# Kernel optimization log

Measured on AMD Instinct MI355X. Metric: run time of the kernel, lower is better.

## Reference

```python
"""Hybrid bidirectional encoder trunk (DEPTH layers) applied to two request groups with the same weights.

Inputs:
  x_prompt   (BATCH, SEQ, D_MODEL)          x_sample   (DEC_BATCH, DEC_SEQ, D_MODEL)
  mem_prompt (BATCH, N_MEM, D_MODEL)        mem_sample (DEC_BATCH, N_MEM, D_MODEL)
  plus the shared parameter arrays.
Outputs: (y_prompt (BATCH, SEQ, D_MODEL), y_sample (DEC_BATCH, DEC_SEQ, D_MODEL)).

Even layers: [short gated conv | sliding-window GQA with sink | memory cross-attn] head groups.
Odd layers:  [axial-rotary GQA | differential attention | memory cross-attn] head groups.
Each layer: pre-RMSNorm -> one combined input projection (branch inputs + SiLU gate path)
-> branches -> concat -> * silu(gate) -> one output projection -> residual add.
"""
import math
import jax, jax.numpy as jnp
from jax import lax
import numpy as np

D_MODEL = 1024
BATCH = 8
SEQ = 8192
DEPTH = 4
DEC_BATCH = 8
DEC_SEQ = 4096

HEAD_DIM = 64
CONV_WIDTH = D_MODEL // 2
CONV_K = 3
SWA_HEADS = D_MODEL // 128
SWA_KV_HEADS = SWA_HEADS // 4
WINDOW = 128
AX_HEADS = D_MODEL // 128
AX_KV_HEADS = AX_HEADS // 4
DIFF_HEADS = D_MODEL // 256
MEM_HEADS = 4
N_MEM = 256
GRID_W = 64
Q_BLOCK = 128
ROPE_THETA = 10000.0
EPS = 1e-6
NEG = -1e30

SWA_Q = SWA_HEADS * HEAD_DIM
SWA_KV = SWA_KV_HEADS * HEAD_DIM
AX_Q = AX_HEADS * HEAD_DIM
AX_KV = AX_KV_HEADS * HEAD_DIM
DIFF_QK = 2 * DIFF_HEADS * HEAD_DIM
DIFF_V = DIFF_HEADS * 2 * HEAD_DIM
MEM_WIDTH = MEM_HEADS * HEAD_DIM
MIX_WIDTH = CONV_WIDTH + SWA_Q + MEM_WIDTH
EVEN_SPLITS = (CONV_WIDTH, CONV_WIDTH, CONV_WIDTH, SWA_Q, SWA_KV, SWA_KV, MEM_WIDTH, MIX_WIDTH)
ODD_SPLITS = (AX_Q, AX_KV, AX_KV, DIFF_QK, DIFF_QK, DIFF_V, MEM_WIDTH, MIX_WIDTH)
IN_WIDTH = sum(EVEN_SPLITS)
N_EVEN = (DEPTH + 1) // 2
N_ODD = DEPTH // 2


def rms_norm(x, g):
    xf = x.astype(jnp.float32)
    y = xf * lax.rsqrt(jnp.mean(xf * xf, axis=-1, keepdims=True) + EPS)
    return (y * g.astype(jnp.float32)).astype(x.dtype)


def heads(t, n):
    return t.reshape(t.shape[:-1] + (n, t.shape[-1] // n))


def split_cols(u, sizes):
    idx = [int(i) for i in np.cumsum(sizes)[:-1]]
    return jnp.split(u, idx, axis=-1)


def rope_angles(pos, dim):
    inv = ROPE_THETA ** (-jnp.arange(0, dim, 2, dtype=jnp.float32) / dim)
    return pos.astype(jnp.float32)[:, None] * inv[None, :]


def apply_rope(x, ang):
    cos = jnp.cos(ang)[None, :, None, :].astype(x.dtype)
    sin = jnp.sin(ang)[None, :, None, :].astype(x.dtype)
    x1, x2 = jnp.split(x, 2, axis=-1)
    return jnp.concatenate([x1 * cos - x2 * sin, x2 * cos + x1 * sin], axis=-1)


def axial_rope(x, row_ang, col_ang):
    half = HEAD_DIM // 2
    return jnp.concatenate([apply_rope(x[..., :half], row_ang),
                            apply_rope(x[..., half:], col_ang)], axis=-1)


def sweep_query_blocks(fn, q):
    b, s = q.shape[:2]
    nb = s // Q_BLOCK
    qb = jnp.moveaxis(q.reshape((b, nb, Q_BLOCK) + q.shape[2:]), 1, 0)
    out = jnp.moveaxis(lax.map(fn, qb), 0, 1)
    return out.reshape((b, s) + out.shape[3:])


def short_conv(gb, gc, hc, w):
    inner = gc * hc
    p = jnp.pad(inner, ((0, 0), (1, 1), (0, 0)))
    conv = p[:, :-2] * w[0] + p[:, 1:-1] * w[1] + p[:, 2:] * w[2]
    return gb * conv


def window_attention(q, k, v, sink):
    b, s, h, d = q.shape
    hkv = k.shape[2]
    g = h // hkv
    nb = s // WINDOW
    qb = q.reshape(b, nb, WINDOW, hkv, g, d)

    def band(t):
        tp = jnp.pad(t.reshape(b, nb, WINDOW, hkv, d), ((0, 0), (1, 1), (0, 0), (0, 0), (0, 0)))
        return jnp.concatenate([tp[:, :-2], tp[:, 1:-1], tp[:, 2:]], axis=2)

    kb, vb = band(k), band(v)
    sc = jnp.einsum('bnqkgd,bnjkd->bnkgqj', qb, kb, preferred_element_type=jnp.float32) * (d ** -0.5)
    blk = jnp.arange(nb)[:, None, None]
    qpos = blk * WINDOW + jnp.arange(WINDOW)[None, :, None]
    kpos = (blk - 1) * WINDOW + jnp.arange(3 * WINDOW)[None, None, :]
    mask = (jnp.abs(qpos - kpos) <= WINDOW) & (kpos >= 0) & (kpos < s)
    sc = jnp.where(mask[None, :, None, None], sc, NEG)
    sink_l = jnp.broadcast_to(sink.astype(jnp.float32).reshape(1, 1, hkv, g, 1, 1), sc.shape[:-1] + (1,))
    p = jax.nn.softmax(jnp.concatenate([sc, sink_l], axis=-1), axis=-1)[..., :-1]
    o = jnp.einsum('bnkgqj,bnjkd->bnqkgd', p.astype(v.dtype), vb)
    return o.reshape(b, s, h * d)


def dense_gqa(q, k, v):
    b, s, h, d = q.shape
    hkv = k.shape[2]
    g = h // hkv
    scale = d ** -0.5

    def block(qi):
        sc = jnp.einsum('bqkgd,bskd->bkgqs', qi, k, preferred_element_type=jnp.float32) * scale
        p = jax.nn.softmax(sc, axis=-1).astype(v.dtype)
        return jnp.einsum('bkgqs,bskd->bqkgd', p, v)

    o = sweep_query_blocks(block, q.reshape(b, s, hkv, g, d))
    return o.reshape(b, s, h * d)


def diff_attention(q, k, v, lam_vec, subln_g, layer):
    b, s, h2, d = q.shape
    h = h2 // 2
    lambda_init = 0.8 - 0.6 * math.exp(-0.3 * layer)
    lv = lam_vec.astype(jnp.float32)
    lam = jnp.exp(jnp.sum(lv[0] * lv[1])) - jnp.exp(jnp.sum(lv[2] * lv[3])) + lambda_init
    scale = d ** -0.5

    def block(qi):
        sc = jnp.einsum('bqhd,bshd->bhqs', qi, k, preferred_element_type=jnp.float32) * scale
        p = jax.nn.softmax(sc, axis=-1).reshape(b, h, 2, qi.shape[1], s)
        a = p[:, :, 0] - lam * p[:, :, 1]
        return jnp.einsum('bhqs,bshe->bqhe', a.astype(v.dtype), v)

    o = sweep_query_blocks(block, q)
    o = rms_norm(o, subln_g) * (1.0 - lambda_init)
    return o.reshape(b, s, h * 2 * d)


def memory_attention(q, mk, mv):
    b, s, hm, d = q.shape
    sc = jnp.einsum('bqhd,bmhd->bhqm', q, mk, preferred_element_type=jnp.float32) * (d ** -0.5)
    p = jax.nn.softmax(sc, axis=-1).astype(mv.dtype)
    return jnp.einsum('bhqm,bmhd->bqhd', p, mv).reshape(b, s, hm * d)


def trunk(x, mem, norm_g, w_in, w_out, mem_norm_g, w_mem_kv, mem_qk_g, conv_w, swa_qk_g,
          swa_sink, ax_qk_g, diff_qk_g, diff_lambda, diff_subln_g):
    b, s, _ = x.shape
    rows = s // GRID_W
    ang_1d = rope_angles(jnp.arange(s), HEAD_DIM)
    row_ang = rope_angles(jnp.repeat(jnp.arange(rows), GRID_W), HEAD_DIM // 2)
    col_ang = rope_angles(jnp.tile(jnp.arange(GRID_W), rows), HEAD_DIM // 2)
    for l in range(DEPTH):
        h = rms_norm(x, norm_g[l])
        u = h @ w_in[l]
        mkv = rms_norm(mem, mem_norm_g[l]) @ w_mem_kv[l]
        mk, mv = jnp.split(mkv, 2, axis=-1)
        mk = rms_norm(heads(mk, MEM_HEADS), mem_qk_g[l, 1])
        mv = heads(mv, MEM_HEADS)
        if l % 2 == 0:
            e = l // 2
            gb, gc, hc, q, k, v, mq, z = split_cols(u, EVEN_SPLITS)
            y1 = short_conv(gb, gc, hc, conv_w[e])
            q = apply_rope(rms_norm(heads(q, SWA_HEADS), swa_qk_g[e, 0]), ang_1d)
            k = apply_rope(rms_norm(heads(k, SWA_KV_HEADS), swa_qk_g[e, 1]), ang_1d)
            y2 = window_attention(q, k, heads(v, SWA_KV_HEADS), swa_sink[e])
        else:
            o = l // 2
            q, k, v, dq, dk, dv, mq, z = split_cols(u, ODD_SPLITS)
            q = axial_rope(rms_norm(heads(q, AX_HEADS), ax_qk_g[o, 0]), row_ang, col_ang)
            k = axial_rope(rms_norm(heads(k, AX_KV_HEADS), ax_qk_g[o, 1]), row_ang, col_ang)
            y1 = dense_gqa(q, k, heads(v, AX_KV_HEADS))
            dq = apply_rope(rms_norm(heads(dq, 2 * DIFF_HEADS), diff_qk_g[o, 0]), ang_1d)
            dk = apply_rope(rms_norm(heads(dk, 2 * DIFF_HEADS), diff_qk_g[o, 1]), ang_1d)
            y2 = diff_attention(dq, dk, heads(dv, DIFF_HEADS), diff_lambda[o], diff_subln_g[o], l)
        mq = rms_norm(heads(mq, MEM_HEADS), mem_qk_g[l, 0])
        ym = memory_attention(mq, mk, mv)
        y = jnp.concatenate([y1, y2, ym], axis=-1)
        x = x + (y * jax.nn.silu(z)) @ w_out[l]
    return x


def setup_inputs(seed: int = 0) -> dict:
    key = jax.random.key(seed)
    ks = jax.random.split(key, 18)
    f32 = jnp.float32
    nrm = lambda k, shp, sc: jax.random.normal(k, shp, f32) * sc
    gain = lambda k, shp: 1.0 + 0.02 * jax.random.normal(k, shp, f32)
    return {
        'x_prompt': nrm(ks[0], (BATCH, SEQ, D_MODEL), 1.0),
        'x_sample': nrm(ks[1], (DEC_BATCH, DEC_SEQ, D_MODEL), 1.0),
        'mem_prompt': nrm(ks[2], (BATCH, N_MEM, D_MODEL), 1.0),
        'mem_sample': nrm(ks[3], (DEC_BATCH, N_MEM, D_MODEL), 1.0),
        'norm_g': gain(ks[4], (DEPTH, D_MODEL)),
        'w_in': nrm(ks[5], (DEPTH, D_MODEL, IN_WIDTH), D_MODEL ** -0.5),
        'w_out': nrm(ks[6], (DEPTH, MIX_WIDTH, D_MODEL), MIX_WIDTH ** -0.5),
        'mem_norm_g': gain(ks[7], (DEPTH, D_MODEL)),
        'w_mem_kv': nrm(ks[8], (DEPTH, D_MODEL, 2 * MEM_WIDTH), D_MODEL ** -0.5),
        'mem_qk_g': gain(ks[9], (DEPTH, 2, HEAD_DIM)),
        'conv_w': nrm(ks[10], (N_EVEN, CONV_K, CONV_WIDTH), CONV_K ** -0.5),
        'swa_qk_g': gain(ks[11], (N_EVEN, 2, HEAD_DIM)),
        'swa_sink': nrm(ks[12], (N_EVEN, SWA_HEADS), 0.5),
        'ax_qk_g': gain(ks[13], (N_ODD, 2, HEAD_DIM)),
        'diff_qk_g': gain(ks[14], (N_ODD, 2, HEAD_DIM)),
        'diff_lambda': nrm(ks[15], (N_ODD, 4, HEAD_DIM), 0.1),
        'diff_subln_g': gain(ks[16], (N_ODD, 2 * HEAD_DIM)),
    }


def reference(x_prompt, x_sample, mem_prompt, mem_sample, norm_g, w_in, w_out, mem_norm_g,
              w_mem_kv, mem_qk_g, conv_w, swa_qk_g, swa_sink, ax_qk_g, diff_qk_g,
              diff_lambda, diff_subln_g):
    y_prompt = trunk(x_prompt, mem_prompt, norm_g, w_in, w_out, mem_norm_g, w_mem_kv, mem_qk_g,
                     conv_w, swa_qk_g, swa_sink, ax_qk_g, diff_qk_g, diff_lambda, diff_subln_g)
    y_sample = trunk(x_sample, mem_sample, norm_g, w_in, w_out, mem_norm_g, w_mem_kv, mem_qk_g,
                     conv_w, swa_qk_g, swa_sink, ax_qk_g, diff_qk_g, diff_lambda, diff_subln_g)
    return (y_prompt, y_sample)
```

## Files before the change

kernel.hip:

```cpp
#include <hip/hip_runtime.h>
#include <hip/hip_cooperative_groups.h>
#include <cstdint>
#include <cstdio>
namespace cg = cooperative_groups;

#ifndef MULTI_LAUNCH
#define MULTI_LAUNCH 0
#endif

#ifndef PROBE_ODD
#define PROBE_ODD 0
#endif
#ifndef PROBE_EVEN
#define PROBE_EVEN 0
#endif
#ifndef PROBE_GIN
#define PROBE_GIN 0
#endif
#define DI __device__ __forceinline__
#define LAS __attribute__((address_space(3)))
typedef unsigned short bf16_t;
typedef short bf16x8 __attribute__((ext_vector_type(8)));
typedef short s16x4 __attribute__((ext_vector_type(4)));
typedef float f32x16 __attribute__((ext_vector_type(16)));
typedef float f32x4 __attribute__((ext_vector_type(4)));
typedef unsigned u32x4 __attribute__((ext_vector_type(4)));
typedef unsigned u32x2 __attribute__((ext_vector_type(2)));

constexpr int NTOK = 98304, NTOKP = 65536, UW = 3840, DM = 1024, MIXW = 1280;
constexpr int NTHREADS = 512;
constexpr int AT = 256;
constexpr int LDS_BYTES = 131072 + 32768;
constexpr float EPSF = 1e-6f;
constexpr float LOG2E = 1.4426950408889634f;
constexpr int NPHASE = 16;

struct Params {
  const float *xp, *xs, *memp, *mems, *norm_g, *w_in, *w_out, *mem_norm_g, *w_mem_kv, *mem_qk_g, *conv_w, *swa_qk_g,
      *swa_sink, *ax_qk_g, *diff_qk_g, *diff_lambda, *diff_subln_g;
  float* out;
  bf16_t *u, *xb, *wt_in, *wt_out, *wt_mem, *memb, *memkv;
  float *rstd, *rstd_mem, *tab1c, *tab1s, *tabac, *tabas, *lam;
  int phase_lo, phase_hi, probe, pad_;
};

typedef __bf16 bf16x2_t __attribute__((ext_vector_type(2)));
typedef float f32x2 __attribute__((ext_vector_type(2)));
DI unsigned cvtpk(float lo, float hi) { f32x2 v = {lo, hi}; bf16x2_t b = __builtin_convertvector(v, bf16x2_t); return __builtin_bit_cast(unsigned, b); }
DI float bf2f(unsigned short b) { return __uint_as_float(((unsigned)b) << 16); }
DI float bflo(unsigned w) { return __uint_as_float(w << 16); }
DI float bfhi(unsigned w) { return __uint_as_float(w & 0xffff0000u); }
DI int ltid() { int t; asm volatile("v_mov_b32 %0, %1" : "=v"(t) : "v"(threadIdx.x)); return t; }
DI int crow(int i, int h) { return (i & 3) + 8 * (i >> 2) + 4 * h; }
DI float swapmax(float v) { auto rr = __builtin_amdgcn_permlane32_swap(__float_as_uint(v), __float_as_uint(v), false, false); return fmaxf(__uint_as_float(rr[0]), __uint_as_float(rr[1])); }
DI float swapsum(float v) { auto rr = __builtin_amdgcn_permlane32_swap(__float_as_uint(v), __float_as_uint(v), false, false); return __uint_as_float(rr[0]) + __uint_as_float(rr[1]); }
DI float shx(float v, int lane, int o) { return __int_as_float(__builtin_amdgcn_ds_bpermute(((lane ^ o) & 63) << 2, __float_as_int(v))); }
DI float silu(float z) { return z / (1.f + __expf(-z)); }
#define MFMA32(a, b, c) __builtin_amdgcn_mfma_f32_32x32x16_bf16((a), (b), (c), 0, 0, 0)

DI void tok_info(int t, int& S, int& seq0, int& pos, int& sq) {
  if (t < NTOKP) { S = 8192; seq0 = t & ~8191; pos = t & 8191; sq = t >> 13; }
  else { int tt = t - NTOKP; S = 4096; seq0 = NTOKP + (tt & ~4095); pos = tt & 4095; sq = 8 + (tt >> 12); }
}

DI void transpose_tile(char* lds, const float* src, const float* g, bf16_t* dst, int K, int N, int k0, int n0) {
  float* tile = (float*)lds;
  const int tid = ltid(), a = tid >> 6, b = tid & 63;
#pragma unroll 4
  for (int i = 0; i < 8; ++i) { int kk = i * 8 + a; float v = src[(size_t)(k0 + kk) * N + n0 + b]; if (g) v *= g[k0 + kk]; tile[kk * 65 + b] = v; }
  __syncthreads();
#pragma unroll 4
  for (int i = 0; i < 8; ++i) { int nn = i * 8 + a; float v = tile[b * 65 + nn]; dst[(size_t)(n0 + nn) * K + k0 + b] = (bf16_t)(cvtpk(v, v) & 0xffffu); }
  __syncthreads();
}

DI void norm_rows(const float* src, bf16_t* dst, float* rstd, int row_begin, int row_end, int gw, int nw) {
  const int lane = ltid() & 63;
  for (int row = row_begin + gw; row < row_end; row += nw) {
    const float* s = src + (size_t)(row - row_begin) * DM; bf16_t* d = dst + (size_t)row * DM;
    f32x4 v[4]; float ss = 0.f;
#pragma unroll
    for (int j = 0; j < 4; ++j) { v[j] = *(const f32x4*)(s + (lane + 64 * j) * 4); ss += v[j][0] * v[j][0] + v[j][1] * v[j][1] + v[j][2] * v[j][2] + v[j][3] * v[j][3]; }
#pragma unroll
    for (int o = 32; o > 0; o >>= 1) ss += shx(ss, lane, o);
    const float rs = rsqrtf(ss * (1.f / DM) + EPSF);
#pragma unroll
    for (int j = 0; j < 4; ++j) { u32x2 w; w.x = cvtpk(v[j][0] * rs, v[j][1] * rs); w.y = cvtpk(v[j][2] * rs, v[j][3] * rs); *(u32x2*)(d + (lane + 64 * j) * 4) = w; }
  }
}

DI void phase_prep(char* lds, const Params& p) {
  const int T_IN = 4 * 16 * 60, T_OUT = 4 * 20 * 16, T_MEM = 4 * 16 * 8;
  for (int t = blockIdx.x; t < T_IN + T_OUT + T_MEM; t += gridDim.x) {
    if (t < T_IN) { int l = t / 960, r = t % 960, kt = r / 60, nt = r % 60;
      transpose_tile(lds, p.w_in + (size_t)l * DM * UW, p.norm_g + l * DM, p.wt_in + (size_t)l * UW * DM, DM, UW, kt * 64, nt * 64); }
    else if (t < T_IN + T_OUT) { int tt = t - T_IN; int l = tt / 320, r = tt % 320, kt = r / 16, nt = r % 16;
      transpose_tile(lds, p.w_out + (size_t)l * MIXW * DM, nullptr, p.wt_out + (size_t)l * DM * MIXW, MIXW, DM, kt * 64, nt * 64); }
    else { int tt = t - T_IN - T_OUT; int l = tt / 128, r = tt % 128, kt = r / 8, nt = r % 8;
      transpose_tile(lds, p.w_mem_kv + (size_t)l * DM * 512, p.mem_norm_g + l * DM, p.wt_mem + (size_t)l * 512 * DM, DM, 512, kt * 64, nt * 64); }
  }
  const int gw = blockIdx.x * 8 + (ltid() >> 6), nw = gridDim.x * 8;
  norm_rows(p.memp, p.memb, p.rstd_mem, 0, 2048, gw, nw);
  norm_rows(p.mems, p.memb, p.rstd_mem, 2048, 4096, gw, nw);
  norm_rows(p.xp, p.xb, p.rstd, 0, NTOKP, gw, nw);
  norm_rows(p.xs, p.xb, p.rstd, NTOKP, NTOK, gw, nw);
  const int gt = blockIdx.x * NTHREADS + ltid(), nt_ = gridDim.x * NTHREADS;
  for (int i = gt; i < 8192 * 32; i += nt_) { int pos = i >> 5, f = i & 31; float inv = powf(10000.f, -(float)(2 * f) / 64.f); float ang = (float)pos * inv; p.tab1c[i] = cosf(ang); p.tab1s[i] = sinf(ang); }
  for (int i = gt; i < 128 * 16; i += nt_) { int pos = i >> 4, f = i & 15; float inv = powf(10000.f, -(float)(2 * f) / 32.f); float ang = (float)pos * inv; p.tabac[i] = cosf(ang); p.tabas[i] = sinf(ang); }
  if (blockIdx.x == 0 && ltid() < 64) {
    const int lane = ltid();
    for (int o = 0; o < 2; ++o) {
      const float* lv = p.diff_lambda + o * 256;
      float a = lv[lane] * lv[64 + lane], b = lv[128 + lane] * lv[192 + lane];
#pragma unroll
      for (int s = 32; s > 0; s >>= 1) { a += shx(a, lane, s); b += shx(b, lane, s); }
      float li = 0.8f - 0.6f * expf(-0.3f * (float)(2 * o + 1));
      if (lane == 0) { p.lam[o * 2] = expf(a) - expf(b) + li; p.lam[o * 2 + 1] = 1.f - li; }
      float g0 = fabsf(p.ax_qk_g[o * 128 + lane]), g1 = fabsf(p.ax_qk_g[o * 128 + 64 + lane]);
      float g2 = fabsf(p.diff_qk_g[o * 128 + lane]), g3 = fabsf(p.diff_qk_g[o * 128 + 64 + lane]);
#pragma unroll
      for (int s = 32; s > 0; s >>= 1) { g0 = fmaxf(g0, shx(g0, lane, s)); g1 = fmaxf(g1, shx(g1, lane, s)); g2 = fmaxf(g2, shx(g2, lane, s)); g3 = fmaxf(g3, shx(g3, lane, s)); }
      if (lane == 0) { p.lam[8 + o * 2] = 8.f * g0 * g1 * 1.02f * LOG2E; p.lam[8 + o * 2 + 1] = 8.f * g2 * g3 * 1.02f * LOG2E; }
    }
  }
}

struct GemmDesc { const bf16_t* A; const bf16_t* Bt; int lda, K, mtiles, ntiles, remap, seg2; };
enum { EPI_IN = 0, EPI_MEM = 1, EPI_OUT = 2 };

DI void head_store(f32x16 v0, f32x16 v1, float rs, int mode, const float* gain, const Params& p, int pos, bf16_t* obase, int ldo, char* stg_wg) {
  const int tid_ = ltid(), lane = tid_ & 63, r = lane & 31, h = lane >> 5;
  char* stg = stg_wg + (tid_ >> 6) * 4096;
  v0 *= rs; v1 *= rs;
  if (mode) {
    float ss = 0.f;
#pragma unroll
// ... 90 lines not shown
    const int qn = q + nbx; const bool has_next = qn < qtot;
    int mtn = mt, ntn = nt; if (has_next) G_TILE(qn, mtn, ntn);
    const bf16_t* Agn = g.A + (size_t)(mtn * 256 + srow) * g.lda + sch * 8;
    const bf16_t* Bgn = g.Bt + (size_t)(ntn * 256 + srow) * g.K + sch * 8;
    f32x16 acc[2][4];
#pragma unroll
    for (int a = 0; a < 2; ++a)
#pragma unroll
      for (int b = 0; b < 4; ++b)
#pragma unroll
        for (int i = 0; i < 16; ++i) acc[a][b][i] = 0.f;
    for (int kt = 0; kt < nk; kt += 2) {
      const bool last = kt + 2 >= nk;
      G_LOAD(Ag, Bg, kt + 1, ra0, rb0);
      __builtin_amdgcn_sched_barrier(0);
      G_COMPUTE(0);
      G_WRITE(1, ra0, rb0);
      __syncthreads();
      if (!last) G_LOAD(Ag, Bg, kt + 2, ra0, rb0); else if (has_next) G_LOAD(Agn, Bgn, 0, ra0, rb0);
      __builtin_amdgcn_sched_barrier(0);
      G_COMPUTE(1);
      if (!last || has_next) G_WRITE(0, ra0, rb0);
      __syncthreads();
    }
    const int n_w = nt * 256 + wn * 128;
    if (EPI == EPI_IN) {
#pragma unroll
      for (int hu = 0; hu < 2; ++hu) {
        const int n_h = n_w + 64 * hu; const float* gain; const int mode = in_mode(p, layer, n_h, gain);
#pragma unroll
        for (int mi = 0; mi < 2; ++mi) {
          const int t = mt * 256 + wm * 64 + mi * 32 + r;
          int S, seq0, pos, sq; tok_info(t, S, seq0, pos, sq);
          head_store(acc[mi][2 * hu], acc[mi][2 * hu + 1], 1.f, mode, gain, p, pos, p.u + (size_t)(t - r) * UW + n_h, UW, lds + 131072);
        }
      }
    } else if (EPI == EPI_MEM) {
#pragma unroll
      for (int hu = 0; hu < 2; ++hu) {
        const int n_h = n_w + 64 * hu, l = n_h >> 9, c = n_h & 511;
        const int mode = c < 256 ? 1 : 0; const float* gain = p.mem_qk_g + (l * 2 + 1) * 64;
#pragma unroll
        for (int mi = 0; mi < 2; ++mi) {
          const int row = mt * 256 + wm * 64 + mi * 32 + r;
          head_store(acc[mi][2 * hu], acc[mi][2 * hu + 1], 1.f, mode, gain, p, 0, p.memkv + (size_t)(row - r) * 2048 + n_h, 2048, lds + 131072);
        }
      }
    } else {
      const int tid_ = ltid(), lane = tid_ & 63, r = lane & 31, h = lane >> 5;
      char* stg = lds + 131072 + (tid_ >> 6) * 4096;
#pragma unroll
      for (int mi = 0; mi < 2; ++mi) {
        const int t0 = mt * 256 + wm * 64 + mi * 32;
        const float* xin0 = layer == 0 ? (t0 < NTOKP ? p.xp + (size_t)t0 * DM : p.xs + (size_t)(t0 - NTOKP) * DM) : p.out + (size_t)t0 * DM;
        float* xo0 = p.out + (size_t)t0 * DM;
#pragma unroll
        for (int ni = 0; ni < 4; ++ni) {
#pragma unroll
          for (int g4 = 0; g4 < 4; ++g4) {
            f32x4 v; v[0] = acc[mi][ni][4 * g4]; v[1] = acc[mi][ni][4 * g4 + 1]; v[2] = acc[mi][ni][4 * g4 + 2]; v[3] = acc[mi][ni][4 * g4 + 3];
            *(f32x4*)(stg + r * 128 + (((2 * g4 + h) ^ (r & 7)) << 4)) = v;
          }
#pragma unroll
          for (int j = 0; j < 4; ++j) {
            const int row = (lane >> 3) + 8 * j, ch = lane & 7;
            const f32x4 a = *(const f32x4*)(stg + row * 128 + ((ch ^ (row & 7)) << 4));
            const size_t off = (size_t)row * DM + n_w + ni * 32 + ch * 4;
            f32x4 xv = *(const f32x4*)(xin0 + off);
            xv += a;
            *(f32x4*)(xo0 + off) = xv;
          }
        }
      }
    }
    if (!has_next) break;
    q = qn; mt = mtn; nt = ntn; Ag = Agn; Bg = Bgn;
  }
#undef G_TILE
#undef G_LOAD
#undef G_WRITE
#undef G_COMPUTE
}

enum { AM_PLAIN = 0, AM_SWA = 1, AM_DIFF = 2 };
struct AttnJob {
  const bf16_t* q;
  const bf16_t* k[2];
  const bf16_t* v;
  int ldk, ldv;
  int tile_lo, tile_hi;
  float m_init, l_init;
  int qpos0;
  bf16_t* o;
  const bf16_t* z;
  float lam, oscale;
  const float* subg;
  int dry;
};

template <int DV, int MODE>
DI void attn_finalize(char* lds, const AttnJob& J, f32x16 (&O)[DV / 32], const float lt, const int wid, const int r, const int h) {
  constexpr int NDV = DV / 32;
  const float inv = 1.f / lt;
// ... 52 lines not shown
  const int tid_wg = ltid(), tid = tid_wg & (AT - 1), lane = tid & 63, wid = tid >> 6, r = lane & 31, h = lane >> 5;
  char* lds = lds_wg + GRP * 65536;
  const int kstream = (NK == 2) ? (wid & 1) : 0;
  bf16x8 qf[4];
  const bf16_t* qrow = J.q + (size_t)r * UW + 8 * h;
#pragma unroll
  for (int ds = 0; ds < 4; ++ds) qf[ds] = *(const bf16x8*)(qrow + 16 * ds);
  f32x16 O[NDV];
#pragma unroll
  for (int d = 0; d < NDV; ++d)
#pragma unroll
    for (int i = 0; i < 16; ++i) O[d][i] = 0.f;
  float m = J.m_init, l = (h == 0) ? J.l_init : 0.f;
  f32x16 Osum;
#pragma unroll
  for (int i = 0; i < 16; ++i) Osum[i] = 0.f;
  const bf16x8 ones = {0x3F80, 0x3F80, 0x3F80, 0x3F80, 0x3F80, 0x3F80, 0x3F80, 0x3F80};
  const int ksrow = tid >> 3, ksch = tid & 7;
  const int kpi = (ksrow & ~12) | ((ksrow & 4) << 1) | ((ksrow & 8) >> 1);
  const int ksoff = kpi * 128 + ((ksch ^ ((kpi >> 1) & 7)) << 4);
  constexpr int VCH = DV / 8;
  constexpr int VI = (64 * VCH) / AT;
  const int vkey0 = tid / VCH, vc8 = (tid % VCH) * 8;
  u32x4 rk0[NK][2], rv0[VI], rk1[NK][2], rv1[VI];
#define A_LOAD(t, rk, rv) do { const size_t kb_ = (size_t)(t) * 64; \
    _Pragma("unroll") for (int s = 0; s < NK; ++s) _Pragma("unroll") for (int i = 0; i < 2; ++i) rk[s][i] = *(const u32x4*)(J.k[s] + (kb_ + ksrow + 32 * i) * J.ldk + ksch * 8); \
    _Pragma("unroll") for (int i = 0; i < VI; ++i) rv[i] = *(const u32x4*)(J.v + (kb_ + vkey0 + (AT / VCH) * i) * J.ldv + vc8); } while (0)
#define A_WRITE(st, rk, rv) do { char* b_ = lds + (st) * 32768; \
    _Pragma("unroll") for (int s = 0; s < NK; ++s) _Pragma("unroll") for (int i = 0; i < 2; ++i) *(u32x4*)(b_ + s * 8192 + i * 4096 + ksoff) = rk[s][i]; \
    _Pragma("unroll") for (int i = 0; i < VI; ++i) { const int key_ = vkey0 + (AT / VCH) * i; \
      *(u32x4*)(b_ + NK * 8192 + ((key_ >> 3) * NDV + (vc8 >> 5)) * 512 + (key_ & 7) * 64 + (vc8 & 31) * 2) = rv[i]; } } while (0)
  const int nt = J.tile_hi - J.tile_lo;
  constexpr bool DEEP2 = FIXM || MODE != AM_DIFF;
  A_LOAD(J.tile_lo, rk0, rv0); A_WRITE(0, rk0, rv0); if (DEEP2) A_LOAD(J.tile_lo + 1, rk1, rv1); __syncthreads();
  const int i16 = lane & 15;
  const int vrd = h * NDV * 512 + (i16 >> 2) * 64 + (((lane >> 4) & 1) * 16 + (i16 & 3) * 4) * 2;
  auto compute = [&](const int stage, const int tile) __attribute__((always_inline)) {
    bool active = true;
    if (MODE == AM_SWA) { const int k0 = tile * 64; active = !(k0 > J.qpos0 + 31 + 128 || k0 + 63 < J.qpos0 - 128); }
    if (active) {
      const char* Kl = lds + stage * 32768 + kstream * 8192 + r * 128;
      f32x16 sA, sB;
#pragma unroll
      for (int i = 0; i < 16; ++i) { sA[i] = 0.f; sB[i] = 0.f; }
      if (NDV == 2) {
        bf16x8 ka[4], kb[4];
#pragma unroll
        for (int ds = 0; ds < 4; ++ds) { const int co = ((2 * ds + h) ^ ((r >> 1) & 7)) << 4; ka[ds] = *(const bf16x8*)(Kl + co); kb[ds] = *(const bf16x8*)(Kl + 4096 + co); }
#pragma unroll
        for (int ds = 0; ds < 4; ++ds) { sA = MFMA32(ka[ds], qf[ds], sA); sB = MFMA32(kb[ds], qf[ds], sB); }
        __builtin_amdgcn_sched_group_barrier(0x100, 4, 0); __builtin_amdgcn_sched_group_barrier(0x008, 2, 0);
        __builtin_amdgcn_sched_group_barrier(0x100, 2, 0); __builtin_amdgcn_sched_group_barrier(0x008, 2, 0);
        __builtin_amdgcn_sched_group_barrier(0x100, 2, 0); __builtin_amdgcn_sched_group_barrier(0x008, 4, 0);
      } else {
#pragma unroll
        for (int ds = 0; ds < 4; ++ds) {
          const int co = ((2 * ds + h) ^ ((r >> 1) & 7)) << 4;
          const bf16x8 ka = *(const bf16x8*)(Kl + co), kb = *(const bf16x8*)(Kl + 4096 + co);
          sA = MFMA32(ka, qf[ds], sA); sB = MFMA32(kb, qf[ds], sB);
        }
      }
      if (MODE == AM_SWA) {
        const int qa = J.qpos0 + r, kbase = tile * 64 + 8 * h;
#pragma unroll
        for (int i = 0; i < 16; ++i) {
          const int ka_ = kbase + 16 * (i >> 3) + (i & 7);
          int d0 = qa - ka_; d0 = d0 < 0 ? -d0 : d0; if (d0 > 128) sA[i] = -INFINITY;
          int d1 = qa - (ka_ + 32); d1 = d1 < 0 ? -d1 : d1; if (d1 > 128) sB[i] = -INFINITY;
        }
      }
      if (FIXM) {
        const float nm = -J.m_init;
#pragma unroll
        for (int i = 0; i < 16; ++i) { sA[i] = __builtin_amdgcn_exp2f(fmaf(sA[i], C, nm)); sB[i] = __builtin_amdgcn_exp2f(fmaf(sB[i], C, nm)); }
      } else {
      float mx = sA[0];
#pragma unroll
      for (int i = 1; i < 16; ++i) mx = fmaxf(mx, sA[i]);
#pragma unroll
      for (int i = 0; i < 16; ++i) mx = fmaxf(mx, sB[i]);
      mx = swapmax(mx);
      const float mn = fmaxf(m, mx * C);
      const float alpha = __builtin_amdgcn_exp2f(m - mn);
      m = mn;
      float ps = 0.f;
#pragma unroll
      for (int i = 0; i < 16; ++i) { sA[i] = __builtin_amdgcn_exp2f(fmaf(sA[i], C, -mn)); sB[i] = __builtin_amdgcn_exp2f(fmaf(sB[i], C, -mn)); ps += sA[i] + sB[i]; }
      l = l * alpha + ps;
#pragma unroll
      for (int d = 0; d < NDV; ++d)
#pragma unroll
        for (int i = 0; i < 16; ++i) O[d][i] *= alpha;
      }
      bf16x8 pf[4];
      { u32x4 w;
        w.x = cvtpk(sA[0], sA[1]); w.y = cvtpk(sA[2], sA[3]); w.z = cvtpk(sA[4], sA[5]); w.w = cvtpk(sA[6], sA[7]); pf[0] = __builtin_bit_cast(bf16x8, w);
        w.x = cvtpk(sA[8], sA[9]); w.y = cvtpk(sA[10], sA[11]); w.z = cvtpk(sA[12], sA[13]); w.w = cvtpk(sA[14], sA[15]); pf[1] = __builtin_bit_cast(bf16x8, w);
        w.x = cvtpk(sB[0], sB[1]); w.y = cvtpk(sB[2], sB[3]); w.z = cvtpk(sB[4], sB[5]); w.w = cvtpk(sB[6], sB[7]); pf[2] = __builtin_bit_cast(bf16x8, w);
        w.x = cvtpk(sB[8], sB[9]); w.y = cvtpk(sB[10], sB[11]); w.z = cvtpk(sB[12], sB[13]); w.w = cvtpk(sB[14], sB[15]); pf[3] = __builtin_bit_cast(bf16x8, w); }
      const char* Vl = lds + stage * 32768 + NK * 8192 + vrd;
      if (FIXM) {
#pragma unroll
        for (int ks = 0; ks < 4; ++ks) Osum = MFMA32(ones, pf[ks], Osum);
      }
#pragma unroll
      for (int ks = 0; ks < 4; ++ks)
#pragma unroll
        for (int d = 0; d < NDV; ++d) {
          const s16x4 lo = __builtin_amdgcn_ds_read_tr16_b64_v4i16((LAS s16x4*)(Vl + ks * 2 * NDV * 512 + d * 512));
          const s16x4 hi = __builtin_amdgcn_ds_read_tr16_b64_v4i16((LAS s16x4*)(Vl + ks * 2 * NDV * 512 + d * 512 + 256));
          const bf16x8 vf = __builtin_shufflevector(lo, hi, 0, 1, 2, 3, 4, 5, 6, 7);
          O[d] = MFMA32(vf, pf[ks], O[d]);
        }
    }
  };
  for (int it = 0; it < nt; it += 2) {
    if (DEEP2) {
      if (it + 2 < nt) A_LOAD(J.tile_lo + it + 2, rk0, rv0);
      compute(0, J.tile_lo + it);
      A_WRITE(1, rk1, rv1);
      __syncthreads();
      if (it + 3 < nt) A_LOAD(J.tile_lo + it + 3, rk1, rv1);
      compute(1, J.tile_lo + it + 1);
      if (it + 2 < nt) A_WRITE(0, rk0, rv0);
      __syncthreads();
    } else {
      compute(0, J.tile_lo + it);
      __builtin_amdgcn_sched_barrier(0);
      A_LOAD(J.tile_lo + it + 1, rk0, rv0); A_WRITE(1, rk0, rv0);
      __syncthreads();
      compute(1, J.tile_lo + it + 1);
      __builtin_amdgcn_sched_barrier(0);
      if (it + 2 < nt) { A_LOAD(J.tile_lo + it + 2, rk0, rv0); A_WRITE(0, rk0, rv0); }
      __syncthreads();
    }
  }
#undef A_LOAD
#undef A_WRITE
  if (J.dry) return;
  const float lt = FIXM ? Osum[0] : swapsum(l);
  attn_finalize<DV, MODE>(lds, J, O, lt, wid, r, h);
}

template <int DV, int NK, int MODE, int GRP>
DI void attn_pipe(char* lds_wg, const AttnJob& J) {
  constexpr int NDV = DV / 32;
  constexpr float C = 0.125f * LOG2E;
  constexpr int KST = NK * 8192, VST = DV * 128, VB = 2 * KST;
  const int tid_wg = ltid(), tid = tid_wg & (AT - 1), lane = tid & 63, wid = tid >> 6, r = lane & 31, h = lane >> 5;
  char* lds = lds_wg + GRP * 65536;
  const int kstream = (NK == 2) ? (wid & 1) : 0;
  bf16x8 qf[4];
  const bf16_t* qrow = J.q + (size_t)r * UW + 8 * h;
#pragma unroll
  for (int ds = 0; ds < 4; ++ds) qf[ds] = *(const bf16x8*)(qrow + 16 * ds);
  f32x16 O[NDV], Osum;
#pragma unroll
  for (int d = 0; d < NDV; ++d)
#pragma unroll
    for (int i = 0; i < 16; ++i) O[d][i] = 0.f;
#pragma unroll
  for (int i = 0; i < 16; ++i) Osum[i] = 0.f;
  const bf16x8 ones = {0x3F80, 0x3F80, 0x3F80, 0x3F80, 0x3F80, 0x3F80, 0x3F80, 0x3F80};
  const float nm = -J.m_init;
  const int ksrow = tid >> 3, ksch = tid & 7;
  const int kpi = (ksrow & ~12) | ((ksrow & 4) << 1) | ((ksrow & 8) >> 1);
  const int ksoff = kpi * 128 + ((ksch ^ ((kpi >> 1) & 7)) << 4);
  constexpr int VCH = DV / 8, VI = (64 * VCH) / AT;
  const int vkey0 = tid / VCH, vc8 = (tid % VCH) * 8;
  u32x4 rk0[NK][2], rv0[VI], rk1[NK][2], rv1[VI];
#define K_LOAD(t, rk) do { const size_t kb_ = (size_t)(t) * 64; \
    _Pragma("unroll") for (int s = 0; s < NK; ++s) _Pragma("unroll") for (int i = 0; i < 2; ++i) rk[s][i] = *(const u32x4*)(J.k[s] + (kb_ + ksrow + 32 * i) * J.ldk + ksch * 8); } while (0)
#define V_LOAD(t, rv) do { const size_t kb_ = (size_t)(t) * 64; \
// ... 137 lines not shown
#pragma unroll
    for (int j = 0; j < 8; ++j) {
      const float gb = (j & 1) ? bfhi(gbw[j >> 1]) : bflo(gbw[j >> 1]);
      const float z = (j & 1) ? bfhi(zw[j >> 1]) : bflo(zw[j >> 1]);
      const float cv = il[j] * cw[c0 + j] + ic[j] * cw[512 + c0 + j] + ir[j] * cw[1024 + c0 + j];
      y[j] = gb * cv * silu(z);
    }
    u32x4 w; w.x = cvtpk(y[0], y[1]); w.y = cvtpk(y[2], y[3]); w.z = cvtpk(y[4], y[5]); w.w = cvtpk(y[6], y[7]);
    if (!dry) *(u32x4*)(ur + c0) = w;
  }
}

DI void phase_mix_odd(char* lds, const Params& p, int layer, int dry) {
  const int grp = __builtin_amdgcn_readfirstlane(ltid() >> 8);
  const int o = layer >> 1, wid = (ltid() >> 6) & 3;
  const int nx = (gridDim.x & 7) == 0 ? 8 : 1, bx = blockIdx.x % nx, bi = (blockIdx.x / nx) * 2 + grp, nbx = (gridDim.x / nx) * 2;
  const float mb_dense = p.lam[8 + o * 2], mb_diff = p.lam[8 + o * 2 + 1];
  const bool fix_dense = mb_dense < 43.f, fix_diff = mb_diff < 43.f;
#pragma unroll 1
  for (int part = 0; part < 2; ++part) {
    const int gshift = part ? 7 : 8, nv = (16 / nx) << gshift;
#pragma unroll 1
    for (int v = bi; v < nv; v += nbx) {
      const int j = ((bx + nx * (v >> gshift)) << gshift) + (v & ((1 << gshift) - 1));
      int g, qb, kvh, seq0, S;
      if (!part) { g = j & 3; qb = (j >> 2) & 63; kvh = (j >> 8) & 1; seq0 = (j >> 9) * 8192; S = 8192; }
      else { g = j & 3; qb = (j >> 2) & 31; kvh = (j >> 7) & 1; seq0 = NTOKP + (j >> 8) * 4096; S = 4096; }
      const int hq = kvh * 4 + g, t0 = seq0 + qb * 128 + 32 * wid;
      AttnJob J;
      bf16_t* qo = p.u + (size_t)t0 * UW + hq * 64;
      J.q = qo; J.o = qo; J.z = p.u + (size_t)t0 * UW + 2560 + hq * 64;
      J.k[0] = J.k[1] = p.u + (size_t)seq0 * UW + 512 + kvh * 64; J.v = p.u + (size_t)seq0 * UW + 640 + kvh * 64; J.ldk = J.ldv = UW;
      J.tile_lo = 0; J.tile_hi = S >> 6; J.l_init = 0.f; J.qpos0 = 0; J.lam = 0.f; J.oscale = 0.f; J.subg = nullptr; J.dry = dry;
      if (fix_dense) { J.m_init = mb_dense; PIPE_CALL(64, 1, AM_PLAIN); }
      else { J.m_init = -1e30f; ATTN_CALL(64, 1, AM_PLAIN, false); }
    }
  }
  const float lam = p.lam[o * 2], osc = p.lam[o * 2 + 1];
#pragma unroll 1
  for (int part = 0; part < 2; ++part) {
    const int gshift = part ? 6 : 7, nv = (32 / nx) << gshift;
#pragma unroll 1
    for (int v = bi; v < nv; v += nbx) {
      const int j = ((bx + nx * (v >> gshift)) << gshift) + (v & ((1 << gshift) - 1));
      int qb, hh, seq0, S;
      if (!part) { qb = j & 127; hh = (j >> 7) & 3; seq0 = (j >> 9) * 8192; S = 8192; }
      else { qb = j & 63; hh = (j >> 6) & 3; seq0 = NTOKP + (j >> 8) * 4096; S = 4096; }
      const int mp = wid & 1, sub = wid >> 1, t0 = seq0 + qb * 64 + sub * 32;
      AttnJob J;
      J.q = p.u + (size_t)t0 * UW + 768 + (2 * hh + mp) * 64;
      J.o = p.u + (size_t)t0 * UW + 768 + hh * 128; J.z = p.u + (size_t)t0 * UW + 2560 + 512 + hh * 128;
      J.k[0] = p.u + (size_t)seq0 * UW + 1280 + (2 * hh) * 64; J.k[1] = J.k[0] + 64; J.v = p.u + (size_t)seq0 * UW + 1792 + hh * 128; J.ldk = J.ldv = UW;
      J.tile_lo = 0; J.tile_hi = S >> 6; J.l_init = 0.f; J.qpos0 = 0; J.lam = lam; J.oscale = osc; J.subg = p.diff_subln_g + o * 128; J.dry = dry;
      if (fix_diff) { J.m_init = mb_diff; ATTN_CALL(128, 2, AM_DIFF, true); }
      else { J.m_init = -1e30f; ATTN_CALL(128, 2, AM_DIFF, false); }
    }
  }
  mem_jobs(lds, p, layer, dry);
}

DI void phase_norm(const Params& p) {
  const int gw = blockIdx.x * 8 + (ltid() >> 6), nw = gridDim.x * 8;
  norm_rows(p.out, p.xb, p.rstd, 0, NTOK, gw, nw);
}

__global__ void __launch_bounds__(NTHREADS, 2) fwd_kernel(Params p) {
  __shared__ __attribute__((aligned(16))) char lds[LDS_BYTES];
  int ph = p.phase_lo;
  if (ph == 0) {
    phase_prep(lds, p);
    ph = 1;
#if !MULTI_LAUNCH
    if (ph < p.phase_hi) cg::this_grid().sync();
#endif
  }
  for (; ph < p.phase_hi; ++ph) {
    {
      const int l = (ph - 1) >> 2, s = (ph - 1) & 3;
      if (s == 0) {
        if (l == 0) { GemmDesc g{p.memb, p.wt_mem, DM, DM, 16, 8, 0, 0}; gemm_phase<EPI_MEM>(lds, p, g, 0); }
        GemmDesc g{p.xb, p.wt_in + (size_t)l * UW * DM, DM, DM, NTOK / 256, UW / 256, 0, 0};
        const int nrep = ((p.probe >> 2) & 1) + 1;
#pragma unroll 1
        for (int rep = 0; rep < nrep; ++rep) gemm_phase<EPI_IN>(lds, p, g, l);
      } else if (s == 1) {
        const int nrep = ((l & 1) ? (p.probe & 1) : ((p.probe >> 1) & 1)) + 1;
#pragma unroll 1
        for (int rep = 0; rep < nrep; ++rep) {
          const int dry = rep + 1 < nrep;
          if (ltid() >> 8) __builtin_amdgcn_s_setprio(1);
          if (l & 1) phase_mix_odd(lds, p, l, dry); else phase_mix_even(lds, p, l, dry);
          __builtin_amdgcn_s_setprio(0);
        }
      } else if (s == 2) {
        GemmDesc g{p.u, p.wt_out + (size_t)l * DM * MIXW, UW, MIXW, NTOK / 256, DM / 256, 1, (l & 1) ? 768 : 1536};
        gemm_phase<EPI_OUT>(lds, p, g, l);
      } else phase_norm(p);
    }
#if !MULTI_LAUNCH
    if (ph + 1 < p.phase_hi) cg::this_grid().sync();
#endif
  }
}

extern "C" void kernel_launch(void* const* d_in, const int* in_sizes, int n_in, void* d_out, int out_size, void* d_ws, size_t ws_size,
                              hipStream_t stream) {
  static int grid_blocks = 0;
  if (!grid_blocks) {
    int dev = 0, cus = 0, per_cu = 0;
    hipGetDevice(&dev);
    hipDeviceGetAttribute(&cus, hipDeviceAttributeMultiprocessorCount, dev);
    hipOccupancyMaxActiveBlocksPerMultiprocessor(&per_cu, fwd_kernel, NTHREADS, 0);
    if (per_cu > 1) per_cu = 1;
    if (per_cu < 1) per_cu = 1;
    grid_blocks = cus * per_cu;
  }
  Params p{};
  p.xp = (const float*)d_in[0]; p.xs = (const float*)d_in[1]; p.memp = (const float*)d_in[2]; p.mems = (const float*)d_in[3];
  p.norm_g = (const float*)d_in[4]; p.w_in = (const float*)d_in[5]; p.w_out = (const float*)d_in[6]; p.mem_norm_g = (const float*)d_in[7];
  p.w_mem_kv = (const float*)d_in[8]; p.mem_qk_g = (const float*)d_in[9]; p.conv_w = (const float*)d_in[10]; p.swa_qk_g = (const float*)d_in[11];
  p.swa_sink = (const float*)d_in[12]; p.ax_qk_g = (const float*)d_in[13]; p.diff_qk_g = (const float*)d_in[14]; p.diff_lambda = (const float*)d_in[15];
  p.diff_subln_g = (const float*)d_in[16];
  p.out = (float*)d_out;
  char* w = (char*)d_ws; size_t off = 0;
  auto take = [&](size_t bytes) { char* r = w + off; off += (bytes + 255) & ~(size_t)255; return r; };
  p.u = (bf16_t*)take((size_t)NTOK * UW * 2);
  p.xb = (bf16_t*)take((size_t)NTOK * DM * 2);
  p.wt_in = (bf16_t*)take((size_t)4 * UW * DM * 2);
  p.wt_out = (bf16_t*)take((size_t)4 * DM * MIXW * 2);
  p.wt_mem = (bf16_t*)take((size_t)2048 * DM * 2);
  p.memb = (bf16_t*)take((size_t)4096 * DM * 2);
  p.memkv = (bf16_t*)take((size_t)4096 * 2048 * 2);
  p.rstd = (float*)take((size_t)NTOK * 4);
  p.rstd_mem = (float*)take(4096 * 4);
  p.tab1c = (float*)take(8192 * 32 * 4); p.tab1s = (float*)take(8192 * 32 * 4);
  p.tabac = (float*)take(128 * 16 * 4); p.tabas = (float*)take(128 * 16 * 4);
  p.lam = (float*)take(256);
  if (off > ws_size) { fprintf(stderr, "workspace too small: need %zu have %zu\n", off, ws_size); return; }
#if MULTI_LAUNCH
  for (int ph = 0; ph < NPHASE; ++ph) {
    p.phase_lo = ph; p.phase_hi = ph + 1;
    hipLaunchKernelGGL(fwd_kernel, dim3(grid_blocks), dim3(NTHREADS), 0, stream, p);
  }
#else
  p.phase_lo = 0; p.phase_hi = NPHASE; p.probe = PROBE_ODD | (PROBE_EVEN << 1) | (PROBE_GIN << 2);
  void* args[] = {&p};
  hipError_t e = hipLaunchCooperativeKernel((void*)fwd_kernel, dim3(grid_blocks), dim3(NTHREADS), args, 0, stream);
  if (e != hipSuccess) fprintf(stderr, "cooperative launch failed: %s (grid %d)\n", hipGetErrorString(e), grid_blocks);
#endif
}
```

Measured before the change: 17.20 ms.

## Fuse RMS-norm into output GEMM epilogue, drop norm phase, pipeline fixed-max attention

Removes the separate per-layer norm phase and its grid sync. The residual-add epilogue of the output GEMM now writes the bf16 copy of the activations and accumulates per-row sum of squares via atomics, and the next input GEMM applies rsqrt scaling in its epilogue. This uses double-buffered row-statistic arrays that are zeroed during the mix phase. The fixed-max attention path gets a single-register-set load pipeline, batched V reads with sched_group_barrier hints, and computes the row sum from the probabilities directly instead of via a ones-MFMA. The grid size is also rounded down to a power of two capped at 256, which may leave some CUs idle, and the unnormalized bf16 rounding changes numerics slightly.

```diff
diff --git a/kernel.hip b/kernel.hip
--- a/kernel.hip
+++ b/kernel.hip
@@ -33,7 +33,7 @@
 constexpr int LDS_BYTES = 131072 + 32768;
 constexpr float EPSF = 1e-6f;
 constexpr float LOG2E = 1.4426950408889634f;
-constexpr int NPHASE = 16;
+constexpr int NPHASE = 13;
 
 struct Params {
   const float *xp, *xs, *memp, *mems, *norm_g, *w_in, *w_out, *mem_norm_g, *w_mem_kv, *mem_qk_g, *conv_w, *swa_qk_g,
@@ -74,7 +74,7 @@
   __syncthreads();
 }
 
-DI void norm_rows(const float* src, bf16_t* dst, float* rstd, int row_begin, int row_end, int gw, int nw) {
+DI void norm_rows(const float* src, bf16_t* dst, float* ssq, int row_begin, int row_end, int gw, int nw) {
   const int lane = ltid() & 63;
   for (int row = row_begin + gw; row < row_end; row += nw) {
     const float* s = src + (size_t)(row - row_begin) * DM; bf16_t* d = dst + (size_t)row * DM;
@@ -83,9 +83,10 @@
     for (int j = 0; j < 4; ++j) { v[j] = *(const f32x4*)(s + (lane + 64 * j) * 4); ss += v[j][0] * v[j][0] + v[j][1] * v[j][1] + v[j][2] * v[j][2] + v[j][3] * v[j][3]; }
 #pragma unroll
     for (int o = 32; o > 0; o >>= 1) ss += shx(ss, lane, o);
-    const float rs = rsqrtf(ss * (1.f / DM) + EPSF);
+    const float rs = ssq ? 1.f : rsqrtf(ss * (1.f / DM) + EPSF);
 #pragma unroll
     for (int j = 0; j < 4; ++j) { u32x2 w; w.x = cvtpk(v[j][0] * rs, v[j][1] * rs); w.y = cvtpk(v[j][2] * rs, v[j][3] * rs); *(u32x2*)(d + (lane + 64 * j) * 4) = w; }
+    if (ssq && lane == 0) ssq[row] = ss;
   }
 }
 
@@ -100,8 +101,8 @@
       transpose_tile(lds, p.w_mem_kv + (size_t)l * DM * 512, p.mem_norm_g + l * DM, p.wt_mem + (size_t)l * 512 * DM, DM, 512, kt * 64, nt * 64); }
   }
   const int gw = blockIdx.x * 8 + (ltid() >> 6), nw = gridDim.x * 8;
-  norm_rows(p.memp, p.memb, p.rstd_mem, 0, 2048, gw, nw);
-  norm_rows(p.mems, p.memb, p.rstd_mem, 2048, 4096, gw, nw);
+  norm_rows(p.memp, p.memb, nullptr, 0, 2048, gw, nw);
+  norm_rows(p.mems, p.memb, nullptr, 2048, 4096, gw, nw);
   norm_rows(p.xp, p.xb, p.rstd, 0, NTOKP, gw, nw);
   norm_rows(p.xs, p.xb, p.rstd, NTOKP, NTOK, gw, nw);
   const int gt = blockIdx.x * NTHREADS + ltid(), nt_ = gridDim.x * NTHREADS;
@@ -258,7 +259,8 @@
         for (int mi = 0; mi < 2; ++mi) {
           const int t = mt * 256 + wm * 64 + mi * 32 + r;
           int S, seq0, pos, sq; tok_info(t, S, seq0, pos, sq);
-          head_store(acc[mi][2 * hu], acc[mi][2 * hu + 1], 1.f, mode, gain, p, pos, p.u + (size_t)(t - r) * UW + n_h, UW, lds + 131072);
+          const float rs = rsqrtf(p.rstd[(layer & 1) * NTOK + t] * (1.f / DM) + EPSF);
+          head_store(acc[mi][2 * hu], acc[mi][2 * hu + 1], rs, mode, gain, p, pos, p.u + (size_t)(t - r) * UW + n_h, UW, lds + 131072);
         }
       }
     } else if (EPI == EPI_MEM) {
@@ -280,6 +282,8 @@
         const int t0 = mt * 256 + wm * 64 + mi * 32;
         const float* xin0 = layer == 0 ? (t0 < NTOKP ? p.xp + (size_t)t0 * DM : p.xs + (size_t)(t0 - NTOKP) * DM) : p.out + (size_t)t0 * DM;
         float* xo0 = p.out + (size_t)t0 * DM;
+        bf16_t* xb0 = p.xb + (size_t)t0 * DM;
+        float ssj[4] = {0.f, 0.f, 0.f, 0.f};
 #pragma unroll
         for (int ni = 0; ni < 4; ++ni) {
 #pragma unroll
@@ -295,6 +299,19 @@
             f32x4 xv = *(const f32x4*)(xin0 + off);
             xv += a;
             *(f32x4*)(xo0 + off) = xv;
+            if (layer < 3) {
+              u32x2 w; w.x = cvtpk(xv[0], xv[1]); w.y = cvtpk(xv[2], xv[3]);
+              *(u32x2*)(xb0 + off) = w;
+              ssj[j] += xv[0] * xv[0] + xv[1] * xv[1] + xv[2] * xv[2] + xv[3] * xv[3];
+            }
+          }
+        }
+        if (layer < 3) {
+#pragma unroll
+          for (int j = 0; j < 4; ++j) {
+            float v = ssj[j];
+            v += shx(v, lane, 1); v += shx(v, lane, 2); v += shx(v, lane, 4);
+            if ((lane & 7) == 0) atomicAdd(p.rstd + ((layer + 1) & 1) * NTOK + t0 + (lane >> 3) + 8 * j, v);
           }
         }
       }
@@ -413,7 +430,8 @@
       *(u32x4*)(b_ + NK * 8192 + ((key_ >> 3) * NDV + (vc8 >> 5)) * 512 + (key_ & 7) * 64 + (vc8 & 31) * 2) = rv[i]; } } while (0)
   const int nt = J.tile_hi - J.tile_lo;
   constexpr bool DEEP2 = FIXM || MODE != AM_DIFF;
-  A_LOAD(J.tile_lo, rk0, rv0); A_WRITE(0, rk0, rv0); if (DEEP2) A_LOAD(J.tile_lo + 1, rk1, rv1); __syncthreads();
+  constexpr bool ONESET = FIXM;
+  A_LOAD(J.tile_lo, rk0, rv0); A_WRITE(0, rk0, rv0); if (ONESET) A_LOAD(J.tile_lo + 1, rk0, rv0); else if (DEEP2) A_LOAD(J.tile_lo + 1, rk1, rv1); __syncthreads();
   const int i16 = lane & 15;
   const int vrd = h * NDV * 512 + (i16 >> 2) * 64 + (((lane >> 4) & 1) * 16 + (i16 & 3) * 4) * 2;
   auto compute = [&](const int stage, const int tile) __attribute__((always_inline)) {
@@ -424,7 +442,7 @@
       f32x16 sA, sB;
 #pragma unroll
       for (int i = 0; i < 16; ++i) { sA[i] = 0.f; sB[i] = 0.f; }
-      if (NDV == 2) {
+      if (NDV == 2 || FIXM) {
         bf16x8 ka[4], kb[4];
 #pragma unroll
         for (int ds = 0; ds < 4; ++ds) { const int co = ((2 * ds + h) ^ ((r >> 1) & 7)) << 4; ka[ds] = *(const bf16x8*)(Kl + co); kb[ds] = *(const bf16x8*)(Kl + 4096 + co); }
@@ -453,7 +471,7 @@
       if (FIXM) {
         const float nm = -J.m_init;
 #pragma unroll
-        for (int i = 0; i < 16; ++i) { sA[i] = __builtin_amdgcn_exp2f(fmaf(sA[i], C, nm)); sB[i] = __builtin_amdgcn_exp2f(fmaf(sB[i], C, nm)); }
+        for (int i = 0; i < 16; ++i) { sA[i] = __builtin_amdgcn_exp2f(fmaf(sA[i], C, nm)); sB[i] = __builtin_amdgcn_exp2f(fmaf(sB[i], C, nm)); l += sA[i] + sB[i]; }
       } else {
       float mx = sA[0];
 #pragma unroll
@@ -481,6 +499,26 @@
         w.x = cvtpk(sB[8], sB[9]); w.y = cvtpk(sB[10], sB[11]); w.z = cvtpk(sB[12], sB[13]); w.w = cvtpk(sB[14], sB[15]); pf[3] = __builtin_bit_cast(bf16x8, w); }
       const char* Vl = lds + stage * 32768 + NK * 8192 + vrd;
       if (FIXM) {
+        bf16x8 vf[4][NDV];
+#pragma unroll
+        for (int ks = 0; ks < 4; ++ks) {
+#pragma unroll
+          for (int d = 0; d < NDV; ++d) {
+            const s16x4 lo = __builtin_amdgcn_ds_read_tr16_b64_v4i16((LAS s16x4*)(Vl + ks * 2 * NDV * 512 + d * 512));
+            const s16x4 hi = __builtin_amdgcn_ds_read_tr16_b64_v4i16((LAS s16x4*)(Vl + ks * 2 * NDV * 512 + d * 512 + 256));
+            vf[ks][d] = __builtin_shufflevector(lo, hi, 0, 1, 2, 3, 4, 5, 6, 7);
+          }
+        }
+#pragma unroll
+        for (int ks = 0; ks < 4; ++ks) {
+#pragma unroll
+          for (int d = 0; d < NDV; ++d) O[d] = MFMA32(vf[ks][d], pf[ks], O[d]);
+        }
+        __builtin_amdgcn_sched_group_barrier(0x100, 4 * NDV, 0); __builtin_amdgcn_sched_group_barrier(0x008, NDV, 0);
+        __builtin_amdgcn_sched_group_barrier(0x100, 2 * NDV, 0); __builtin_amdgcn_sched_group_barrier(0x008, NDV, 0);
+        __builtin_amdgcn_sched_group_barrier(0x100, 2 * NDV, 0); __builtin_amdgcn_sched_group_barrier(0x008, 2 * NDV, 0);
+      } else {
+      if (FIXM) {
 #pragma unroll
         for (int ks = 0; ks < 4; ++ks) Osum = MFMA32(ones, pf[ks], Osum);
       }
@@ -493,10 +531,22 @@
           const bf16x8 vf = __builtin_shufflevector(lo, hi, 0, 1, 2, 3, 4, 5, 6, 7);
           O[d] = MFMA32(vf, pf[ks], O[d]);
         }
+      }
     }
   };
   for (int it = 0; it < nt; it += 2) {
-    if (DEEP2) {
+    if (ONESET) {
+      A_WRITE(1, rk0, rv0);
+      if (it + 2 < nt) A_LOAD(J.tile_lo + it + 2, rk0, rv0);
+      __builtin_amdgcn_sched_barrier(0);
+      compute(0, J.tile_lo + it);
+      __syncthreads();
+      if (it + 2 < nt) A_WRITE(0, rk0, rv0);
+      if (it + 3 < nt) A_LOAD(J.tile_lo + it + 3, rk0, rv0);
+      __builtin_amdgcn_sched_barrier(0);
+      compute(1, J.tile_lo + it + 1);
+      __syncthreads();
+    } else if (DEEP2) {
       if (it + 2 < nt) A_LOAD(J.tile_lo + it + 2, rk0, rv0);
       compute(0, J.tile_lo + it);
       A_WRITE(1, rk1, rv1);
@@ -519,7 +569,7 @@
 #undef A_LOAD
 #undef A_WRITE
   if (J.dry) return;
-  const float lt = FIXM ? Osum[0] : swapsum(l);
+  const float lt = swapsum(l);
   attn_finalize<DV, MODE>(lds, J, O, lt, wid, r, h);
 }
 
@@ -723,7 +773,7 @@
       J.q = qo; J.o = qo; J.z = p.u + (size_t)t0 * UW + 2560 + hq * 64;
       J.k[0] = J.k[1] = p.u + (size_t)seq0 * UW + 512 + kvh * 64; J.v = p.u + (size_t)seq0 * UW + 640 + kvh * 64; J.ldk = J.ldv = UW;
       J.tile_lo = 0; J.tile_hi = S >> 6; J.l_init = 0.f; J.qpos0 = 0; J.lam = 0.f; J.oscale = 0.f; J.subg = nullptr; J.dry = dry;
-      if (fix_dense) { J.m_init = mb_dense; PIPE_CALL(64, 1, AM_PLAIN); }
+      if (fix_dense) { J.m_init = mb_dense; ATTN_CALL(64, 1, AM_PLAIN, true); }
       else { J.m_init = -1e30f; ATTN_CALL(64, 1, AM_PLAIN, false); }
     }
   }
@@ -767,7 +817,7 @@
   }
   for (; ph < p.phase_hi; ++ph) {
     {
-      const int l = (ph - 1) >> 2, s = (ph - 1) & 3;
+      const int l = (ph - 1) / 3, s = (ph - 1) - 3 * l;
       if (s == 0) {
         if (l == 0) { GemmDesc g{p.memb, p.wt_mem, DM, DM, 16, 8, 0, 0}; gemm_phase<EPI_MEM>(lds, p, g, 0); }
         GemmDesc g{p.xb, p.wt_in + (size_t)l * UW * DM, DM, DM, NTOK / 256, UW / 256, 0, 0};
@@ -779,6 +829,10 @@
 #pragma unroll 1
         for (int rep = 0; rep < nrep; ++rep) {
           const int dry = rep + 1 < nrep;
+          if (rep == 0) {
+            float* z = p.rstd + ((l + 1) & 1) * NTOK;
+            for (int i = blockIdx.x * NTHREADS + ltid(); i < NTOK; i += gridDim.x * NTHREADS) z[i] = 0.f;
+          }
           if (ltid() >> 8) __builtin_amdgcn_s_setprio(1);
           if (l & 1) phase_mix_odd(lds, p, l, dry); else phase_mix_even(lds, p, l, dry);
           __builtin_amdgcn_s_setprio(0);
@@ -786,7 +840,7 @@
       } else if (s == 2) {
         GemmDesc g{p.u, p.wt_out + (size_t)l * DM * MIXW, UW, MIXW, NTOK / 256, DM / 256, 1, (l & 1) ? 768 : 1536};
         gemm_phase<EPI_OUT>(lds, p, g, l);
-      } else phase_norm(p);
+      }
     }
 #if !MULTI_LAUNCH
     if (ph + 1 < p.phase_hi) cg::this_grid().sync();
@@ -804,7 +858,8 @@
     hipOccupancyMaxActiveBlocksPerMultiprocessor(&per_cu, fwd_kernel, NTHREADS, 0);
     if (per_cu > 1) per_cu = 1;
     if (per_cu < 1) per_cu = 1;
-    grid_blocks = cus * per_cu;
+    int cap = cus * per_cu; if (cap > 256) cap = 256;
+    grid_blocks = 8; while (grid_blocks * 2 <= cap) grid_blocks *= 2;
   }
   Params p{};
   p.xp = (const float*)d_in[0]; p.xs = (const float*)d_in[1]; p.memp = (const float*)d_in[2]; p.mems = (const float*)d_in[3];
@@ -822,7 +877,7 @@
   p.wt_mem = (bf16_t*)take((size_t)2048 * DM * 2);
   p.memb = (bf16_t*)take((size_t)4096 * DM * 2);
   p.memkv = (bf16_t*)take((size_t)4096 * 2048 * 2);
-  p.rstd = (float*)take((size_t)NTOK * 4);
+  p.rstd = (float*)take((size_t)NTOK * 4 * 2);
   p.rstd_mem = (float*)take(4096 * 4);
   p.tab1c = (float*)take(8192 * 32 * 4); p.tab1s = (float*)take(8192 * 32 * 4);
   p.tabac = (float*)take(128 * 16 * 4); p.tabas = (float*)take(128 * 16 * 4);
```

Result: faster. 16.40 ms (-4.6%).
